# Performance work log

Hardware: AMD Instinct MI355X
Metric: run time of the kernel (lower is better)

## Reference

```python
"""Hybrid decoder block (parallel head groups, Hymba-style integration).

One residual layer over all SEQ positions, causal throughout:
  1. x += W_out( concat[ retention heads | stick-breaking heads ] )( RMSNorm(x) )
     A single combined input projection produces the columns of both head groups.
     - retention group (RetNet): rotary q/k, multi-scale per-head exponential decay,
       chunkwise-recurrent form (parallel inside 128-token chunks, recurrent state
       across chunks), per-head RMS group norm, swish output gate.
     - stick-breaking group: QK-norm, beta = sigmoid(q.k/sqrt(d)), weight
       beta[t,s] * prod_{s<j<t}(1-beta[t,j]) in log space, strictly causal,
       swept in 128-query blocks, no positional encoding.
  2. x += cross-attention (4 heads, QK-norm, softmax) into 256 memory tokens.
  3. x += squared-ReLU MLP (hidden 4*D_MODEL).
Inputs:  x (BATCH, SEQ, D_MODEL) f32, mem (BATCH, 256, D_MODEL) f32,
         positions (BATCH, SEQ) int32, per-layer weights stacked on a DEPTH axis.
Output:  (BATCH, SEQ, D_MODEL).
"""
import jax, jax.numpy as jnp
from jax import lax

D_MODEL = 1024
BATCH = 4
SEQ = 4096
DEPTH = 1

MEM_LEN = 256
RET_WIDTH = D_MODEL // 2
RET_HEADS = 4
RET_DK = RET_WIDTH // RET_HEADS
RET_DV = RET_WIDTH // RET_HEADS
SB_WIDTH = D_MODEL - RET_WIDTH
SB_HEADS = 8
SB_DH = SB_WIDTH // SB_HEADS
MIX_WIDTH = RET_WIDTH + SB_WIDTH
IN_COLS = 4 * RET_WIDTH + 3 * SB_WIDTH
X_HEADS = 4
X_DH = D_MODEL // X_HEADS
D_FF = 4 * D_MODEL
CHUNK = 128
Q_BLOCK = 128
ROPE_BASE = 10000.0
EPS = 1e-6


def rms_norm(t, gain):
    tf = t.astype(jnp.float32)
    return tf * lax.rsqrt(jnp.mean(tf * tf, axis=-1, keepdims=True) + EPS) * gain.astype(jnp.float32)


def split_heads(t, n_heads):
    b, s, _ = t.shape
    return t.reshape(b, s, n_heads, -1).transpose(0, 2, 1, 3)


def merge_heads(t):
    b, h, s, d = t.shape
    return t.transpose(0, 2, 1, 3).reshape(b, s, h * d)


def rotary(t, positions):
    d = t.shape[-1]
    inv_freq = ROPE_BASE ** (-jnp.arange(0, d, 2, dtype=jnp.float32) / d)
    ang = positions.astype(jnp.float32)[:, None, :, None] * inv_freq
    cos, sin = jnp.cos(ang), jnp.sin(ang)
    tf = t.astype(jnp.float32)
    t1, t2 = tf[..., : d // 2], tf[..., d // 2:]
    return jnp.concatenate([t1 * cos - t2 * sin, t2 * cos + t1 * sin], axis=-1)


def chunkwise_retention(q, k, v):
    b, h, s, dk = q.shape
    dv = v.shape[-1]
    n_chunks = s // CHUNK
    log_gamma = jnp.log1p(-(2.0 ** (-5.0 - jnp.arange(h, dtype=jnp.float32))))
    idx = jnp.arange(CHUNK, dtype=jnp.float32)
    rel = idx[:, None] - idx[None, :]
    causal = rel >= 0
    decay_in = jnp.where(causal, jnp.exp(log_gamma[:, None, None] * jnp.where(causal, rel, 0.0)), 0.0)
    q_decay = jnp.exp(log_gamma[:, None] * (idx + 1.0))
    k_decay = jnp.exp(log_gamma[:, None] * (CHUNK - 1.0 - idx))
    chunk_decay = jnp.exp(log_gamma * CHUNK)

    def to_chunks(t):
        return t.astype(jnp.float32).reshape(b, h, n_chunks, CHUNK, -1).transpose(2, 0, 1, 3, 4)

    qc, kc, vc = to_chunks(q), to_chunks(k), to_chunks(v)

    def step(state, inp):
        qi, ki, vi = inp
        scores = jnp.einsum('bhqd,bhkd->bhqk', qi, ki) * decay_in
        out = (jnp.einsum('bhqk,bhkv->bhqv', scores, vi)
               + jnp.einsum('bhqd,bhdv->bhqv', qi * q_decay[None, :, :, None], state))
        state = (state * chunk_decay[None, :, None, None]
                 + jnp.einsum('bhkd,bhkv->bhdv', ki * k_decay[None, :, :, None], vi))
        return state, out

    state0 = jnp.zeros((b, h, dk, dv), jnp.float32)
    _, out = lax.scan(step, state0, (qc, kc, vc))
    return out.transpose(1, 2, 0, 3, 4).reshape(b, h, s, dv)


def stick_breaking_attention(q, k, v):
    b, h, s, d = q.shape
    scale = d ** -0.5
    n_blocks = s // Q_BLOCK
    qb = q.astype(jnp.float32).reshape(b, h, n_blocks, Q_BLOCK, d).transpose(2, 0, 1, 3, 4)
    kf = k.astype(jnp.float32)
    vf = v.astype(jnp.float32)
    kpos = jnp.arange(s)

    def block(args):
        qi, start = args
        z = jnp.einsum('bhqd,bhkd->bhqk', qi, kf) * scale
        qpos = start + jnp.arange(Q_BLOCK)
        mask = kpos[None, :] < qpos[:, None]
        log_beta = jax.nn.log_sigmoid(z)
        log_one_minus = jnp.where(mask, jax.nn.log_sigmoid(-z), 0.0)
        tail = lax.cumsum(log_one_minus, axis=3, reverse=True) - log_one_minus
        w = jnp.where(mask, jnp.exp(log_beta + tail), 0.0)
        return jnp.einsum('bhqk,bhkd->bhqd', w, vf)

    starts = jnp.arange(n_blocks, dtype=jnp.int32) * Q_BLOCK
    out = lax.map(block, (qb, starts))
    return out.transpose(1, 2, 0, 3, 4).reshape(b, h, s, d)


def setup_inputs(seed: int = 0) -> dict:
    key = jax.random.key(seed)
    ks = jax.random.split(key, 20)

    def w(k, shape, fan_in):
        return jax.random.normal(k, shape, jnp.float32) * (fan_in ** -0.5)

    def gain(k, shape):
        return 1.0 + 0.02 * jax.random.normal(k, shape, jnp.float32)

    x = jax.random.normal(ks[0], (BATCH, SEQ, D_MODEL), jnp.float32)
    mem = jax.random.normal(ks[1], (BATCH, MEM_LEN, D_MODEL), jnp.float32)
    offset = jax.random.randint(ks[2], (BATCH,), 0, 1024, dtype=jnp.int32)
    positions = (offset[:, None] + jnp.arange(SEQ, dtype=jnp.int32)[None, :]).astype(jnp.int32)
    return {
        "x": x,
        "mem": mem,
        "positions": positions,
        "g_mix": gain(ks[3], (DEPTH, D_MODEL)),
        "w_in": w(ks[4], (DEPTH, D_MODEL, IN_COLS), D_MODEL),
        "ret_gn_g": gain(ks[5], (DEPTH, RET_HEADS, RET_DV)),
        "sb_q_g": gain(ks[6], (DEPTH, SB_HEADS, SB_DH)),
        "sb_k_g": gain(ks[7], (DEPTH, SB_HEADS, SB_DH)),
        "w_out": w(ks[8], (DEPTH, MIX_WIDTH, D_MODEL), MIX_WIDTH),
        "g_xattn": gain(ks[9], (DEPTH, D_MODEL)),
        "g_mem": gain(ks[10], (DEPTH, D_MODEL)),
        "w_xq": w(ks[11], (DEPTH, D_MODEL, D_MODEL), D_MODEL),
        "w_xkv": w(ks[12], (DEPTH, D_MODEL, 2 * D_MODEL), D_MODEL),
        "xq_g": gain(ks[13], (DEPTH, X_HEADS, X_DH)),
        "xk_g": gain(ks[14], (DEPTH, X_HEADS, X_DH)),
        "w_xo": w(ks[15], (DEPTH, D_MODEL, D_MODEL), D_MODEL),
        "g_mlp": gain(ks[16], (DEPTH, D_MODEL)),
        "w_up": w(ks[17], (DEPTH, D_MODEL, D_FF), D_MODEL),
        "w_down": w(ks[18], (DEPTH, D_FF, D_MODEL), D_FF),
    }


def reference(x, mem, positions, g_mix, w_in, ret_gn_g, sb_q_g, sb_k_g, w_out,
              g_xattn, g_mem, w_xq, w_xkv, xq_g, xk_g, w_xo, g_mlp, w_up, w_down):
    R, S = RET_WIDTH, SB_WIDTH
    for layer in range(DEPTH):
        h = rms_norm(x, g_mix[layer])
        proj = h @ w_in[layer].astype(jnp.float32)
        rq, rk, rv, rg, sq, sk, sv = jnp.split(
            proj, [R, 2 * R, 3 * R, 4 * R, 4 * R + S, 4 * R + 2 * S], axis=-1)

        rq = rotary(split_heads(rq, RET_HEADS), positions)
        rk = rotary(split_heads(rk, RET_HEADS), positions) * (RET_DK ** -0.5)
        ro = chunkwise_retention(rq, rk, split_heads(rv, RET_HEADS))
        ro = rms_norm(ro, ret_gn_g[layer][None, :, None, :])
        ro = merge_heads(ro) * jax.nn.silu(rg)

        sq = rms_norm(split_heads(sq, SB_HEADS), sb_q_g[layer][None, :, None, :])
        sk = rms_norm(split_heads(sk, SB_HEADS), sb_k_g[layer][None, :, None, :])
        so = merge_heads(stick_breaking_attention(sq, sk, split_heads(sv, SB_HEADS)))

        mix = jnp.concatenate([ro, so], axis=-1)
        x = x + (mix @ w_out[layer].astype(jnp.float32)).astype(x.dtype)

        hx = rms_norm(x, g_xattn[layer])
        m = rms_norm(mem, g_mem[layer])
        xq = rms_norm(split_heads(hx @ w_xq[layer].astype(jnp.float32), X_HEADS),
                      xq_g[layer][None, :, None, :])
        xk, xv = jnp.split(m @ w_xkv[layer].astype(jnp.float32), 2, axis=-1)
        xk = rms_norm(split_heads(xk, X_HEADS), xk_g[layer][None, :, None, :])
        xv = split_heads(xv, X_HEADS)
        scores = jnp.einsum('bhqd,bhkd->bhqk', xq, xk) * (X_DH ** -0.5)
        probs = jax.nn.softmax(scores, axis=-1)
        xo = merge_heads(jnp.einsum('bhqk,bhkd->bhqd', probs, xv))
        x = x + (xo @ w_xo[layer].astype(jnp.float32)).astype(x.dtype)

        hm = rms_norm(x, g_mlp[layer])
        up = jnp.square(jax.nn.relu(hm @ w_up[layer].astype(jnp.float32)))
        x = x + (up @ w_down[layer].astype(jnp.float32)).astype(x.dtype)
    return x
```

## Files before the change

kernel.hip:

```cpp
#include <hip/hip_runtime.h>
#include <stdint.h>
#include <cstdio>

#define LAS __attribute__((address_space(3)))
#define GAS __attribute__((address_space(1)))
typedef unsigned short bf16;
typedef short bf16x8 __attribute__((ext_vector_type(8)));
typedef float f32x4 __attribute__((ext_vector_type(4)));
typedef unsigned u32x4 __attribute__((ext_vector_type(4)));
typedef unsigned u32x2 __attribute__((ext_vector_type(2)));
typedef GAS unsigned gu32;

#ifndef MK_N_LAUNCHES
#define MK_N_LAUNCHES 1
#endif
constexpr int NPHASE = 11;
constexpr int NWAVES = 8, NTHR = 512;

constexpr int BATCH = 4, SEQ = 4096, DM = 1024, M = BATCH * SEQ;
constexpr int NIN = 3584, FF = 4096, MEML = 256, MROWS = BATCH * MEML;
constexpr int NPROJ = 2560, P_RQ = 0, P_RK = 512, P_RG = 1024, P_SQ = 1536, P_SK = 2048;
constexpr int NT = 1536, TC_RK = 0, TC_RV = 512, TC_SV = 1024;
constexpr float EPS = 1e-6f;

constexpr size_t MiB = 1u << 20;
constexpr size_t WS_CTL = 0, CTL_ZERO_BYTES = 64 * 1024;
constexpr size_t WS_WIN = 1 * MiB, WS_WOUT = 8 * MiB, WS_WXQ = 10 * MiB, WS_WXKV = 12 * MiB, WS_WXO = 16 * MiB, WS_WUP = 18 * MiB, WS_WDN = 26 * MiB;
constexpr size_t WS_RINV1 = 34 * MiB, WS_RINVM = 34 * MiB + 64 * 1024;
constexpr size_t WS_SSQ2 = 241 * MiB, WS_SSQ3 = 242 * MiB, WS_SSQQ = 243 * MiB;
constexpr size_t WS_MEMB = 35 * MiB, WS_MEMK = 37 * MiB, WS_MEMV = 39 * MiB;
constexpr size_t WS_ROPE = 41 * MiB;
constexpr size_t WS_XB = 49 * MiB, WS_MIX = 49 * MiB;
constexpr size_t WS_PROJ = 81 * MiB;
constexpr size_t WS_T = 161 * MiB;
constexpr size_t WS_KVS = 209 * MiB;
constexpr size_t WS_X1B = 81 * MiB, WS_XQ = 113 * MiB, WS_XO = 145 * MiB;
constexpr size_t WS_X2B = 193 * MiB;
constexpr size_t WS_HID = 49 * MiB;
constexpr size_t WS_END = 244 * MiB;

constexpr int LDS_BYTES = 147456;
constexpr int MISC_OFF = 144 * 1024 - 256;

__device__ const double INVF[64] = {1.0, 0.8659643233600653, 0.7498942093324559, 0.6493816315762113, 0.5623413251903491, 0.4869675251658631, 0.4216965034285822, 0.3651741272548377, 0.31622776601683794, 0.27384196342643613, 0.23713737056616552, 0.2053525026457146, 0.1778279410038923, 0.1539926526059492, 0.1333521432163324, 0.11547819846894582, 0.1, 0.08659643233600653, 0.07498942093324558, 0.06493816315762113, 0.05623413251903491, 0.04869675251658631, 0.042169650342858224, 0.03651741272548377, 0.03162277660168379, 0.027384196342643614, 0.023713737056616554, 0.02053525026457146, 0.01778279410038923, 0.01539926526059492, 0.01333521432163324, 0.011547819846894581, 0.01, 0.008659643233600654, 0.007498942093324558, 0.006493816315762113, 0.005623413251903491, 0.004869675251658631, 0.004216965034285823, 0.003651741272548377, 0.0031622776601683794, 0.0027384196342643613, 0.0023713737056616554, 0.002053525026457146, 0.0017782794100389228, 0.001539926526059492, 0.001333521432163324, 0.0011547819846894581, 0.001, 0.0008659643233600654, 0.0007498942093324559, 0.0006493816315762113, 0.0005623413251903491, 0.0004869675251658631, 0.00042169650342858224, 0.0003651741272548377, 0.00031622776601683794, 0.0002738419634264361, 0.00023713737056616554, 0.0002053525026457146, 0.00017782794100389227, 0.0001539926526059492, 0.0001333521432163324, 0.00011547819846894582};

__device__ __forceinline__ float bflo(unsigned u) { return __uint_as_float(u << 16); }
__device__ __forceinline__ float bfhi(unsigned u) { return __uint_as_float(u & 0xffff0000u); }
__device__ __forceinline__ float bf2f(bf16 v) { return __uint_as_float(((unsigned)v) << 16); }
__device__ __forceinline__ unsigned f2bf(float f) { unsigned u = __float_as_uint(f); return (u + 0x7fffu + ((u >> 16) & 1u)) >> 16; }
__device__ __forceinline__ unsigned pk2(float lo, float hi) { return f2bf(lo) | (f2bf(hi) << 16); }
__device__ __forceinline__ float wave_sum(float v) {
#pragma unroll
    for (int o = 1; o < 64; o <<= 1) v += __shfl_xor(v, o);
    return v;
}
__device__ __forceinline__ float wave_max(float v) {
#pragma unroll
    for (int o = 1; o < 64; o <<= 1) v = fmaxf(v, __shfl_xor(v, o));
    return v;
}
#define CBAR() asm volatile("" ::: "memory")
__device__ __forceinline__ float lg2gamma(int h) { return h == 0 ? -0.04580368961312479f : h == 1 ? -0.02272007650008353f : h == 2 ? -0.011315313227834146f : -0.005646563141142063f; }

#define XB_TMO      128
#define XB_XCNT(j)  (256  + 64 * (j))
#define XB_XSUB(j)  (1280 + 64 * (j))
#define XB_XGEN(j)  (2304 + 64 * (j))
#define XB_TOP      3328
#define XB_TOPGEN   3392
#define XCD_BAR_WORDS 3456
#define XB_SPIN_CAP (1u << 22)
__device__ __forceinline__ unsigned xb_ld(unsigned* p)              { return __hip_atomic_load(p, __ATOMIC_RELAXED, __HIP_MEMORY_SCOPE_AGENT); }
__device__ __forceinline__ unsigned xb_add(unsigned* p, unsigned v) { return __hip_atomic_fetch_add(p, v, __ATOMIC_RELAXED, __HIP_MEMORY_SCOPE_AGENT); }
__device__ __forceinline__ unsigned xb_xcc_id() { return (unsigned)__builtin_amdgcn_s_getreg((3 << 11) | 20) & 0xFu; }
#define XB_SPIN(cond, bar) do { unsigned _sp = 0; while (cond) { __builtin_amdgcn_s_sleep(1); \
    if ((++_sp & 255u) == 0u) { if (xb_ld(&(bar)[XB_TMO])) break; if (_sp > XB_SPIN_CAP) { atomicAdd(&(bar)[XB_TMO], 1u); break; } } } } while (0)
struct XcdBarrier { unsigned* bar; unsigned x; volatile LAS unsigned* st; };
__device__ __forceinline__ XcdBarrier xcd_barrier_post(unsigned* bar, volatile LAS unsigned* st) {
    XcdBarrier b; b.bar = bar; b.x = xb_xcc_id(); b.st = st;
    if (threadIdx.x == 0) (void)xb_add(&bar[XB_XCNT(b.x)], 1u);
    return b;
}
__device__ __forceinline__ void xcd_barrier_complete(unsigned* bar, unsigned x, unsigned& nloc, unsigned& nx) {
    const unsigned G = gridDim.x * gridDim.y * gridDim.z;
    unsigned sum, cnt, mine, sp = 0u;
    for (;;) {
        sum = 0u; cnt = 0u; mine = 0u;
#pragma unroll
        for (unsigned j = 0; j < 16; ++j) { const unsigned c = xb_ld(&bar[XB_XCNT(j)]); sum += c; cnt += (c > 0u) ? 1u : 0u; mine = (j == x) ? c : mine; }
        if (sum == G) break;
        __builtin_amdgcn_s_sleep(1);
        if ((++sp & 255u) == 0u) { if (xb_ld(&bar[XB_TMO])) break; if (sp > XB_SPIN_CAP) { atomicAdd(&bar[XB_TMO], 1u); break; } }
    }
    nloc = mine > 0u ? mine : 1u; nx = cnt > 0u ? cnt : 1u;
}
__device__ __forceinline__ void xcd_barrier(const XcdBarrier& b) {
    asm volatile("s_waitcnt vmcnt(0)" ::: "memory");
    __syncthreads();
    if (threadIdx.x == 0) {
        unsigned* bar = b.bar;
        __builtin_amdgcn_s_waitcnt(0);
        unsigned nloc = b.st[0], nx = b.st[1];
        if (nloc == 0u) { xcd_barrier_complete(bar, b.x, nloc, nx); b.st[0] = nloc; b.st[1] = nx; }
        const unsigned old = xb_add(&bar[XB_XSUB(b.x)], 1u);
        const unsigned gen = old / nloc;
        if (old + 1u == (gen + 1u) * nloc) {
            __builtin_amdgcn_fence(__ATOMIC_RELEASE, "agent");
            asm volatile("s_waitcnt vmcnt(0)" ::: "memory");
            const unsigned og = xb_add(&bar[XB_TOP], 1u);
            const unsigned tg = og / nx;
            if (og + 1u == (tg + 1u) * nx) xb_add(&bar[XB_TOPGEN], 1u);
            else XB_SPIN(xb_ld(&bar[XB_TOPGEN]) == tg, bar);
            __builtin_amdgcn_fence(__ATOMIC_ACQUIRE, "agent");
            xb_add(&bar[XB_XGEN(b.x)], 1u);
            asm volatile("s_waitcnt vmcnt(0)" ::: "memory");
        } else {
            XB_SPIN(xb_ld(&bar[XB_XGEN(b.x)]) == gen, bar);
            __builtin_amdgcn_fence(__ATOMIC_ACQUIRE, "agent");
            asm volatile("s_waitcnt vmcnt(0)" ::: "memory");
        }
    }
    __syncthreads();
}

struct Args { const void* in[19]; float* out; unsigned char* ws; int ph_lo, ph_hi, li, pad; };
struct Frame {
    LAS unsigned char* lds;
    int tid, lane, wave, G, bid;
    const float *x, *mem; const int* pos;
    const float *g_mix, *w_in, *ret_gn_g, *sb_q_g, *sb_k_g, *w_out, *g_xattn, *g_mem, *w_xq, *w_xkv, *xq_g, *xk_g, *w_xo, *g_mlp, *w_up, *w_down;
    float* out; unsigned char* ws;
};

__device__ __forceinline__ int inproj_src_col(int np) {
    const int pn = np >> 8, p = np & 255, seg = pn >> 1, half = pn & 1, bj = p >> 7, wc = (p >> 5) & 3, i = p & 31;
    if (seg <= 1) { const int h = 2 * half + bj, g = 4 * wc + (i >> 3), e = i & 7; return seg * 512 + h * 128 + (e < 4 ? 4 * g + e : 64 + 4 * g + e - 4); }
    if (seg == 4 || seg == 5) { const int head = 4 * half + wc; return seg * 512 + head * 64 + 32 * bj + i; }
    return np;
}
template <bool PERM_IN>
__device__ void conv_weight(const Frame& F, const float* W, const float* g, bf16* Wt, int K, int N) {
    LAS float* T = (LAS float*)F.lds;
    const int tk = K / 64, tn = N / 64, nt = tk * tn;
    for (int t = F.bid; t < nt; t += F.G) {
        const int k0 = (t / tn) * 64, n0 = (t % tn) * 64;
        __syncthreads();
#pragma unroll
        for (int i = 0; i < 2; ++i) {
            const int r = (F.tid >> 4) + 32 * i, c = (F.tid & 15) * 4;
            const int sc = PERM_IN ? inproj_src_col(n0 + c) : n0 + c;
            f32x4 v = *(const f32x4*)(W + (size_t)(k0 + r) * N + sc);
            const float gg = g ? g[k0 + r] : 1.f;
            T[r * 65 + c + 0] = v[0] * gg; T[r * 65 + c + 1] = v[1] * gg; T[r * 65 + c + 2] = v[2] * gg; T[r * 65 + c + 3] = v[3] * gg;
        }
        __syncthreads();
#pragma unroll
        for (int i = 0; i < 2; ++i) {
            const int n = (F.tid >> 4) + 32 * i, k = (F.tid & 15) * 4;
            u32x2 o; o[0] = pk2(T[(k + 0) * 65 + n], T[(k + 1) * 65 + n]); o[1] = pk2(T[(k + 2) * 65 + n], T[(k + 3) * 65 + n]);
            *(u32x2*)(Wt + (size_t)(n0 + n) * K + k0 + k) = o;
        }
    }
    __syncthreads();
}
__device__ void rows_prep(const Frame& F, const float* X, bf16* Xb, float* rinv, int rows) {
    const int gw = F.bid * NWAVES + F.wave, GW = F.G * NWAVES;
    for (int r = gw; r < rows; r += GW) {
        float ss = 0.f;
#pragma unroll
// ... 467 lines not shown
#pragma unroll
            for (int i = 0; i < 16; ++i) x[i] = 0.f;
#pragma unroll
            for (int s = 0; s < 4; ++s) x = MFMA32(kf[s], qf[s], x);
            const bool diag = (k0 == q0);
            f32x16 tt, ll;
#pragma unroll
            for (int i = 0; i < 16; ++i) {
                const int key = (i & 3) + 8 * (i >> 2) + 4 * hh;
                const bool valid = !diag || (key < r);
                const float t = x[i] * c1;
                const float l = __builtin_amdgcn_logf(1.f + __builtin_amdgcn_exp2f(t));
                tt[i] = valid ? t : -1e30f; ll[i] = valid ? l : 0.f;
            }
            float gt[4], pt[4];
#pragma unroll
            for (int g = 0; g < 4; ++g) {
                ll[4 * g + 2] += ll[4 * g + 3]; ll[4 * g + 1] += ll[4 * g + 2]; ll[4 * g] += ll[4 * g + 1];
                gt[g] = ll[4 * g]; pt[g] = __shfl_xor(gt[g], 32);
            }
            const float T0 = gt[0] + pt[0], T1 = gt[1] + pt[1], T2 = gt[2] + pt[2], T3 = gt[3] + pt[3];
            const float R2 = T3, R1 = R2 + T2, R0 = R1 + T1;
            float bs[4];
            bs[0] = carry + R0 + (hh == 0 ? pt[0] : 0.f); bs[1] = carry + R1 + (hh == 0 ? pt[1] : 0.f);
            bs[2] = carry + R2 + (hh == 0 ? pt[2] : 0.f); bs[3] = carry + (hh == 0 ? pt[3] : 0.f);
            carry += R0 + T0;
#pragma unroll
            for (int i = 0; i < 16; ++i) x[i] = __builtin_amdgcn_exp2f(tt[i] - (bs[i >> 2] + ll[i]));
#pragma unroll
            for (int ks = 0; ks < 2; ++ks) {
                const bf16x8 pf = pack8(x[8 * ks], x[8 * ks + 1], x[8 * ks + 2], x[8 * ks + 3], x[8 * ks + 4], x[8 * ks + 5], x[8 * ks + 6], x[8 * ks + 7]);
                u32x4 v0; v0[0] = vl[0][ks][0][0]; v0[1] = vl[0][ks][0][1]; v0[2] = vl[0][ks][1][0]; v0[3] = vl[0][ks][1][1];
                u32x4 v1; v1[0] = vl[1][ks][0][0]; v1[1] = vl[1][ks][0][1]; v1[2] = vl[1][ks][1][0]; v1[3] = vl[1][ks][1][1];
                o0 = MFMA32(pf, __builtin_bit_cast(bf16x8, v0), o0);
                o1 = MFMA32(pf, __builtin_bit_cast(bf16x8, v1), o1);
            }
            if (__all(carry > thresh)) break;
        }
        bf16* op = mix + ((size_t)b * SEQ + q0 + 4 * hh) * DM + 512 + hd * 64 + r;
#pragma unroll
        for (int i = 0; i < 16; ++i) {
            const int qr = (i & 3) + 8 * (i >> 2);
            op[(size_t)qr * DM] = (bf16)f2bf(o0[i]);
            op[(size_t)qr * DM + 32] = (bf16)f2bf(o1[i]);
        }
    }
}
__device__ void ret_kv(const Frame& F, const bf16* T, float* KVs) {
    const int lane = F.lane, r = lane & 31, hh = lane >> 5, mt = F.wave >> 1, nt0 = (F.wave & 1) * 2;
    for (int u = F.bid; u < BATCH * 4 * 32; u += F.G) {
        const int c = u & 31, h = (u >> 5) & 3, b = u >> 7, s0 = c * 128;
        const bf16* vp = T + ((size_t)b * NT + TC_RV + h * 128 + 32 * mt + r) * SEQ + s0 + 8 * hh;
        const bf16* kp0 = T + ((size_t)b * NT + TC_RK + h * 128 + 32 * nt0 + r) * SEQ + s0 + 8 * hh;
        const bf16* kp1 = kp0 + (size_t)32 * SEQ;
        f32x16 a0, a1;
#pragma unroll
        for (int i = 0; i < 16; ++i) { a0[i] = 0.f; a1[i] = 0.f; }
#pragma unroll
        for (int ks = 0; ks < 8; ++ks) {
            const bf16x8 vf = *(const bf16x8*)(vp + 16 * ks), k0f = *(const bf16x8*)(kp0 + 16 * ks), k1f = *(const bf16x8*)(kp1 + 16 * ks);
            a0 = MFMA32(vf, k0f, a0); a1 = MFMA32(vf, k1f, a1);
        }
        const float g128 = __builtin_amdgcn_exp2f(128.f * lg2gamma(h));
        float* op = KVs + (size_t)u * 16384 + (size_t)(32 * mt + 4 * hh) * 128 + 32 * nt0 + r;
#pragma unroll
        for (int i = 0; i < 16; ++i) { const int row = (i & 3) + 8 * (i >> 2); op[row * 128] = a0[i] * g128; op[row * 128 + 32] = a1[i] * g128; }
    }
}
__device__ void ret_scan(const Frame& F, float* KVs, int wb, int nwb) {
    for (int it = (F.bid - wb) * NTHR + F.tid; it < 16 * 4096; it += nwb * NTHR) {
        const int bh = it >> 12, e4 = (it & 4095) * 4;
        const float g128 = __builtin_amdgcn_exp2f(128.f * lg2gamma(bh & 3));
        float* p = KVs + (size_t)bh * 32 * 16384 + e4;
        f32x4 st = (f32x4){0.f, 0.f, 0.f, 0.f};
#pragma unroll 1
        for (int cb = 0; cb < 4; ++cb) {
            f32x4 t[8];
#pragma unroll
            for (int c = 0; c < 8; ++c) t[c] = *(const f32x4*)(p + (size_t)(cb * 8 + c) * 16384);
#pragma unroll
            for (int c = 0; c < 8; ++c) { *(f32x4*)(p + (size_t)(cb * 8 + c) * 16384) = st; st = st * g128 + t[c]; }
        }
    }
}
__device__ void ret_out(const Frame& F, const bf16* proj, const bf16* T, const float* KVs, bf16* mix) {
    const int lane = F.lane, r = lane & 31, hh = lane >> 5;
    const int gw = F.bid * NWAVES + F.wave, GW = F.G * NWAVES;
    for (int wu = gw; wu < BATCH * 4 * 32 * 4; wu += GW) {
        const int u = wu >> 2, wq = wu & 3, c = u & 31, h = (u >> 5) & 3, b = u >> 7;
        const int q0 = c * 128 + 32 * wq;
        bf16x8 qf[8];
        {
            const bf16* qp = proj + ((size_t)b * SEQ + q0 + r) * NPROJ + P_RQ + h * 128 + 8 * hh;
#pragma unroll
            for (int s = 0; s < 8; ++s) qf[s] = *(const bf16x8*)(qp + 16 * s);
        }
        f32x16 o[4];
#pragma unroll
        for (int n = 0; n < 4; ++n)
#pragma unroll
            for (int i = 0; i < 16; ++i) o[n][i] = 0.f;
        {
            const float* sp = KVs + (size_t)u * 16384 + (size_t)r * 128 + 8 * hh;
#pragma unroll
            for (int n = 0; n < 4; ++n)
#pragma unroll
                for (int ks = 0; ks < 8; ++ks) {
                    const f32x4 lo = *(const f32x4*)(sp + n * 32 * 128 + 16 * ks), hi = *(const f32x4*)(sp + n * 32 * 128 + 16 * ks + 4);
                    o[n] = MFMA32(qf[ks], pack8(lo[0], lo[1], lo[2], lo[3], hi[0], hi[1], hi[2], hi[3]), o[n]);
                }
        }
        for (int kt = 0; kt <= wq; ++kt) {
            const int k0 = c * 128 + 32 * kt;
            f32x16 x;
#pragma unroll
            for (int i = 0; i < 16; ++i) x[i] = 0.f;
            {
                const bf16* kp = proj + ((size_t)b * SEQ + k0 + r) * NPROJ + P_RK + h * 128 + 8 * hh;
#pragma unroll
                for (int s = 0; s < 8; ++s) x = MFMA32(*(const bf16x8*)(kp + 16 * s), qf[s], x);
            }
            if (kt == wq) {
#pragma unroll
                for (int i = 0; i < 16; ++i) { const int key = (i & 3) + 8 * (i >> 2) + 4 * hh; x[i] = (key <= r) ? x[i] : 0.f; }
            }
#pragma unroll
            for (int ks = 0; ks < 2; ++ks) {
                const bf16x8 pf = pack8(x[8 * ks], x[8 * ks + 1], x[8 * ks + 2], x[8 * ks + 3], x[8 * ks + 4], x[8 * ks + 5], x[8 * ks + 6], x[8 * ks + 7]);
#pragma unroll
                for (int n = 0; n < 4; ++n) {
                    const bf16* vp = T + ((size_t)b * NT + TC_RV + h * 128 + 32 * n + r) * SEQ + k0 + 16 * ks + 4 * hh;
                    const u32x2 lo = *(const u32x2*)(vp), hi = *(const u32x2*)(vp + 8);
                    u32x4 vv; vv[0] = lo[0]; vv[1] = lo[1]; vv[2] = hi[0]; vv[3] = hi[1];
                    o[n] = MFMA32(pf, __builtin_bit_cast(bf16x8, vv), o[n]);
                }
            }
        }
#pragma unroll
        for (int i = 0; i < 16; ++i) {
            float ss = o[0][i] * o[0][i] + o[1][i] * o[1][i] + o[2][i] * o[2][i] + o[3][i] * o[3][i];
            ss += __shfl_xor(ss, 1); ss += __shfl_xor(ss, 2); ss += __shfl_xor(ss, 4); ss += __shfl_xor(ss, 8); ss += __shfl_xor(ss, 16);
            const float inv = rsqrtf(ss * (1.f / 128.f) + EPS);
            const size_t row = (size_t)b * SEQ + q0 + (i & 3) + 8 * (i >> 2) + 4 * hh;
#pragma unroll
            for (int n = 0; n < 4; ++n) {
                const int dv = h * 128 + 32 * n + r;
                const float g = bf2f(proj[row * NPROJ + P_RG + dv]);
                const float val = o[n][i] * inv * F.ret_gn_g[dv] * (g / (1.f + __expf(-g)));
                mix[row * DM + dv] = (bf16)f2bf(val);
            }
        }
    }
}
__device__ void xattn_mfma(const Frame& F, const bf16* xq, const float* ssqq, const bf16* memk, const bf16* memvT, bf16* xo) {
    const int lane = F.lane, r = lane & 31, hh = lane >> 5;
    LAS bf16* qs = (LAS bf16*)(F.lds + F.wave * 16896);
    const int gw = F.bid * NWAVES + F.wave, GW = F.G * NWAVES;
    for (int wu = gw; wu < BATCH * 4 * 128; wu += GW) {
        const int qb = wu & 127, h = (wu >> 7) & 3, b = wu >> 9, q0 = qb * 32;
        CBAR();
#pragma unroll
        for (int i = 0; i < 16; ++i) {
            const int id = i * 64 + lane, row = id >> 5, ch = id & 31;
            const size_t grow = (size_t)b * SEQ + q0 + row;
            const u32x4 v = *(const u32x4*)(xq + grow * DM + h * 256 + ch * 8);
            const f32x4 pq = *(const f32x4*)(ssqq + grow * 16 + h * 4);
            const float sc = rsqrtf(((pq[0] + pq[1]) + (pq[2] + pq[3])) * (1.f / 256.f) + EPS) * 0.09016844005556021f;
            const f32x4 g0 = *(const f32x4*)(F.xq_g + h * 256 + ch * 8), g1 = *(const f32x4*)(F.xq_g + h * 256 + ch * 8 + 4);
            u32x4 w;
            w[0] = pk2(bflo(v[0]) * sc * g0[0], bfhi(v[0]) * sc * g0[1]); w[1] = pk2(bflo(v[1]) * sc * g0[2], bfhi(v[1]) * sc * g0[3]);
            w[2] = pk2(bflo(v[2]) * sc * g1[0], bfhi(v[2]) * sc * g1[1]); w[3] = pk2(bflo(v[3]) * sc * g1[2], bfhi(v[3]) * sc * g1[3]);
            *(LAS u32x4*)(qs + row * 264 + ch * 8) = w;
        }
        CBAR();
        f32x16 o[8];
#pragma unroll
        for (int n = 0; n < 8; ++n)
#pragma unroll
            for (int i = 0; i < 16; ++i) o[n][i] = 0.f;
        float m = 0.f, l = 0.f;
        const bf16* vbase = memvT + ((size_t)(b * 4 + h) * 256 + r) * MEML + 4 * hh;
        for (int kt = 0; kt < 8; ++kt) {
            const int k0 = kt * 32;
            f32x16 x;
#pragma unroll
            for (int i = 0; i < 16; ++i) x[i] = 0.f;
            {
                const bf16* kp = memk + ((size_t)b * MEML + k0 + r) * DM + h * 256 + 8 * hh;
#pragma unroll
                for (int sg = 0; sg < 4; ++sg) {
#pragma unroll
                    for (int s = 4 * sg; s < 4 * sg + 4; ++s) x = MFMA32(*(const bf16x8*)(kp + 16 * s), *(LAS bf16x8*)(qs + r * 264 + 16 * s + 8 * hh), x);
                    __builtin_amdgcn_sched_barrier(0);
                }
            }
            float tmax = x[0];
#pragma unroll
            for (int i = 1; i < 16; ++i) tmax = fmaxf(tmax, x[i]);
            tmax = fmaxf(tmax, __shfl_xor(tmax, 32));
            if (kt == 0) m = tmax;
            else if (__any(tmax > m + 8.f)) {
                const float mn = fmaxf(m, tmax), alpha = __builtin_amdgcn_exp2f(m - mn);
                m = mn; l *= alpha;
#pragma unroll
                for (int i = 0; i < 16; ++i) {
                    const float ai = __shfl(alpha, (i & 3) + 8 * (i >> 2) + 4 * hh);
#pragma unroll
                    for (int n = 0; n < 8; ++n) o[n][i] *= ai;
                }
            }
            float ps = 0.f;
#pragma unroll
            for (int i = 0; i < 16; ++i) { x[i] = __builtin_amdgcn_exp2f(x[i] - m); ps += x[i]; }
            ps += __shfl_xor(ps, 32);
            l += ps;
#pragma unroll
            for (int ks = 0; ks < 2; ++ks) {
                const bf16x8 pf = pack8(x[8 * ks], x[8 * ks + 1], x[8 * ks + 2], x[8 * ks + 3], x[8 * ks + 4], x[8 * ks + 5], x[8 * ks + 6], x[8 * ks + 7]);
#pragma unroll
                for (int ng = 0; ng < 2; ++ng) {
#pragma unroll
                    for (int n = 4 * ng; n < 4 * ng + 4; ++n) {
                        const bf16* vp = vbase + (size_t)(32 * n) * MEML + k0 + 16 * ks;
                        const u32x2 lo = *(const u32x2*)(vp), hi = *(const u32x2*)(vp + 8);
                        u32x4 vv; vv[0] = lo[0]; vv[1] = lo[1]; vv[2] = hi[0]; vv[3] = hi[1];
                        o[n] = MFMA32(pf, __builtin_bit_cast(bf16x8, vv), o[n]);
                    }
                    __builtin_amdgcn_sched_barrier(0);
                }
            }
        }
        const float linv = 1.f / l;
#pragma unroll
        for (int i = 0; i < 16; ++i) {
            const int qr = (i & 3) + 8 * (i >> 2) + 4 * hh;
            const float li = __shfl(linv, qr);
            bf16* op = xo + ((size_t)b * SEQ + q0 + qr) * DM + h * 256 + r;
#pragma unroll
            for (int n = 0; n < 8; ++n) op[32 * n] = (bf16)f2bf(o[n][i] * li);
        }
    }
}

__global__ void __launch_bounds__(NTHR, 2) fwd_kernel(Args args) {
    extern __shared__ __attribute__((aligned(16))) unsigned char lds_raw[];
    Frame F;
    F.lds = (LAS unsigned char*)lds_raw;
    F.tid = threadIdx.x; F.lane = F.tid & 63; F.wave = __builtin_amdgcn_readfirstlane(F.tid >> 6);
    F.G = gridDim.x; F.bid = blockIdx.x;
    F.x = (const float*)args.in[0]; F.mem = (const float*)args.in[1]; F.pos = (const int*)args.in[2];
    F.g_mix = (const float*)args.in[3]; F.w_in = (const float*)args.in[4]; F.ret_gn_g = (const float*)args.in[5];
    F.sb_q_g = (const float*)args.in[6]; F.sb_k_g = (const float*)args.in[7]; F.w_out = (const float*)args.in[8];
    F.g_xattn = (const float*)args.in[9]; F.g_mem = (const float*)args.in[10]; F.w_xq = (const float*)args.in[11];
    F.w_xkv = (const float*)args.in[12]; F.xq_g = (const float*)args.in[13]; F.xk_g = (const float*)args.in[14];
    F.w_xo = (const float*)args.in[15]; F.g_mlp = (const float*)args.in[16]; F.w_up = (const float*)args.in[17]; F.w_down = (const float*)args.in[18];
    F.out = args.out; F.ws = args.ws;
    unsigned char* ws = args.ws;
    volatile LAS unsigned* MISC = (volatile LAS unsigned*)(F.lds + MISC_OFF);
    if (F.tid < 64) MISC[F.tid] = 0u;
    __syncthreads();
    XcdBarrier bar; bar.bar = (unsigned*)(ws + WS_CTL) + 1024 + args.li * 4096; bar.x = 0; bar.st = nullptr;
    if (MK_N_LAUNCHES != NPHASE) bar = xcd_barrier_post(bar.bar, MISC + 8);
#define GRID_BAR() do { if (MK_N_LAUNCHES != NPHASE) xcd_barrier(bar); } while (0)
    const int lo = args.ph_lo, hi = args.ph_hi;
#define IN(k) (lo <= (k) && (k) < hi)
#define BOTH(k) (IN(k) && IN((k) + 1))

    bf16* Wt_in = (bf16*)(ws + WS_WIN); bf16* Wt_out = (bf16*)(ws + WS_WOUT); bf16* Wt_xq = (bf16*)(ws + WS_WXQ); bf16* Wt_xkv = (bf16*)(ws + WS_WXKV);
    bf16* Wt_xo = (bf16*)(ws + WS_WXO); bf16* Wt_up = (bf16*)(ws + WS_WUP); bf16* Wt_dn = (bf16*)(ws + WS_WDN);
    float* rinv1 = (float*)(ws + WS_RINV1); float* rinvm = (float*)(ws + WS_RINVM); float* ssq2 = (float*)(ws + WS_SSQ2); float* ssq3 = (float*)(ws + WS_SSQ3); float* ssqq = (float*)(ws + WS_SSQQ);
    bf16* memb = (bf16*)(ws + WS_MEMB); bf16* memk = (bf16*)(ws + WS_MEMK); bf16* memvT = (bf16*)(ws + WS_MEMV);
    float2* cs = (float2*)(ws + WS_ROPE);
    bf16* xb = (bf16*)(ws + WS_XB); bf16* mix = (bf16*)(ws + WS_MIX); bf16* proj = (bf16*)(ws + WS_PROJ);
    bf16* x1b = (bf16*)(ws + WS_X1B); bf16* xq = (bf16*)(ws + WS_XQ); bf16* xo = (bf16*)(ws + WS_XO); bf16* x2b = (bf16*)(ws + WS_X2B); bf16* hid = (bf16*)(ws + WS_HID); bf16* T = (bf16*)(ws + WS_T); float* KVs = (float*)(ws + WS_KVS);

    if (IN(0)) {
        conv_weight<true>(F, F.w_in, F.g_mix, Wt_in, DM, NIN);
        conv_weight<false>(F, F.w_out, nullptr, Wt_out, DM, DM);
        conv_weight<false>(F, F.w_xq, F.g_xattn, Wt_xq, DM, DM);
        conv_weight<false>(F, F.w_xkv, F.g_mem, Wt_xkv, DM, 2 * DM);
        conv_weight<false>(F, F.w_xo, nullptr, Wt_xo, DM, DM);
        conv_weight<false>(F, F.w_up, F.g_mlp, Wt_up, DM, FF);
        conv_weight<false>(F, F.w_down, nullptr, Wt_dn, FF, DM);
        rows_prep(F, F.x, xb, rinv1, M);
        rows_prep(F, F.mem, memb, rinvm, MROWS);
        rope_table(F, cs);
        if (BOTH(0)) GRID_BAR();
    }
    if (IN(1)) {
        { EpiInProj E{proj, rinv1, cs, F.sb_q_g, F.sb_k_g, T}; gemm_big(F, xb, Wt_in, NIN, DM, E); }
        if (BOTH(1)) GRID_BAR();
    }
    if (IN(2)) {
        ret_kv(F, T, KVs);
        sb_mfma(F, proj, T, mix);
        if (BOTH(2)) GRID_BAR();
    }
    if (IN(3)) {
        const int nmk = (F.G > 128) ? 64 : 0;
        if (nmk == 0 || F.bid < nmk) { Frame Fm = F; if (nmk) Fm.G = nmk; EpiMemKV E{memk, memvT, rinvm, F.xk_g}; gemm_phase_v1(Fm, memb, Wt_xkv, MROWS, 2 * DM, DM, E); }
        if (nmk == 0 || F.bid >= nmk) ret_scan(F, KVs, nmk, F.G - nmk);
        if (BOTH(3)) GRID_BAR();
    }
    if (IN(4)) {
        ret_out(F, proj, T, KVs, mix);
        if (BOTH(4)) GRID_BAR();
    }
    if (IN(5)) {
        EpiResid E{F.x, F.out, x1b, ssq2}; gemm_big(F, mix, Wt_out, DM, DM, E);
        if (BOTH(5)) GRID_BAR();
    }
    if (IN(6)) {
        EpiXQ E{xq, ssq2, ssqq}; gemm_big(F, x1b, Wt_xq, DM, DM, E);
        if (BOTH(6)) GRID_BAR();
    }
    if (IN(7)) {
        xattn_mfma(F, xq, ssqq, memk, memvT, xo);
        if (BOTH(7)) GRID_BAR();
    }
    if (IN(8)) {
        EpiResid E{F.out, F.out, x2b, ssq3}; gemm_big(F, xo, Wt_xo, DM, DM, E);
        if (BOTH(8)) GRID_BAR();
    }
    if (IN(9)) {
        EpiUp E{hid, ssq3}; gemm_big(F, x2b, Wt_up, FF, DM, E);
        if (BOTH(9)) GRID_BAR();
    }
    if (IN(10)) {
        EpiDown E{F.out}; gemm_big(F, hid, Wt_dn, DM, FF, E);
    }
#undef IN
#undef BOTH
}

extern "C" void kernel_launch(void* const* d_in, const int* in_sizes, int n_in, void* d_out, int out_size, void* d_ws, size_t ws_size, hipStream_t stream) {
    static int grid = 0;
    if (grid == 0) {
        if (n_in != 19 || in_sizes[0] != M * DM || out_size != M * DM || ws_size < WS_END) { fprintf(stderr, "kernel_launch: unexpected shapes (n_in %d, in0 %d, out %d, ws %zu); nothing launched\n", n_in, n_in > 0 ? in_sizes[0] : -1, out_size, ws_size); grid = -1; return; }
        int dev = 0, cus = 0, per_cu = 0;
        if (hipGetDevice(&dev) != hipSuccess || hipDeviceGetAttribute(&cus, hipDeviceAttributeMultiprocessorCount, dev) != hipSuccess) { grid = -1; return; }
        if (hipFuncSetAttribute((const void*)fwd_kernel, hipFuncAttributeMaxDynamicSharedMemorySize, LDS_BYTES) != hipSuccess) { fprintf(stderr, "kernel_launch: hipFuncSetAttribute failed\n"); grid = -1; return; }
        if (hipOccupancyMaxActiveBlocksPerMultiprocessor(&per_cu, (const void*)fwd_kernel, NTHR, LDS_BYTES) != hipSuccess || per_cu < 1) fprintf(stderr, "kernel_launch: occupancy query reports %d per CU\n", per_cu);
        (void)hipGetLastError();
        grid = cus;
    }
    if (grid < 0) return;
    (void)hipMemsetAsync((char*)d_ws + WS_CTL, 0, CTL_ZERO_BYTES, stream);
    Args a{};
    for (int i = 0; i < 19; ++i) a.in[i] = d_in[i];
    a.out = (float*)d_out; a.ws = (unsigned char*)d_ws;
    for (int li = 0; li < MK_N_LAUNCHES; ++li) {
        a.ph_lo = (MK_N_LAUNCHES == NPHASE) ? li : 0; a.ph_hi = (MK_N_LAUNCHES == NPHASE) ? li + 1 : NPHASE; a.li = li; a.pad = 0;
        hipLaunchKernelGGL(fwd_kernel, dim3(grid), dim3(NTHR), LDS_BYTES, stream, a);
    }
}
```

Before: 883.4 us.

## Share memory K/V tiles across waves in LDS for cross-attention

```diff
diff --git a/kernel.hip b/kernel.hip
--- a/kernel.hip
+++ b/kernel.hip
@@ -15,6 +15,9 @@
 #define MK_N_LAUNCHES 1
 #endif
 constexpr int NPHASE = 11;
+#ifndef PROBE_MASK
+#define PROBE_MASK 0
+#endif
 constexpr int NWAVES = 8, NTHR = 512;
 
 constexpr int BATCH = 4, SEQ = 4096, DM = 1024, M = BATCH * SEQ;
@@ -788,48 +791,47 @@
         }
     }
 }
+constexpr int XK_ROW = 528, XV_ROW = 80, XV_OFF = 32 * XK_ROW, XBUF = XV_OFF + 256 * XV_ROW;
 __device__ void xattn_mfma(const Frame& F, const bf16* xq, const float* ssqq, const bf16* memk, const bf16* memvT, bf16* xo) {
-    const int lane = F.lane, r = lane & 31, hh = lane >> 5;
-    LAS bf16* qs = (LAS bf16*)(F.lds + F.wave * 16896);
-    const int gw = F.bid * NWAVES + F.wave, GW = F.G * NWAVES;
-    for (int wu = gw; wu < BATCH * 4 * 128; wu += GW) {
-        const int qb = wu & 127, h = (wu >> 7) & 3, b = wu >> 9, q0 = qb * 32;
-        CBAR();
-#pragma unroll
-        for (int i = 0; i < 16; ++i) {
-            const int id = i * 64 + lane, row = id >> 5, ch = id & 31;
-            const size_t grow = (size_t)b * SEQ + q0 + row;
-            const u32x4 v = *(const u32x4*)(xq + grow * DM + h * 256 + ch * 8);
+    const int tid = F.tid, lane = F.lane, r = lane & 31, hh = lane >> 5, qg = F.wave >> 1, dh = F.wave & 1;
+    const int kr = (r & ~12) | ((r & 4) << 1) | ((r & 8) >> 1);
+    for (int u = F.bid; u < BATCH * 4 * 32; u += F.G) {
+        const int qblk = u & 31, h = (u >> 5) & 3, b = u >> 7, q0 = qblk * 128 + 32 * qg;
+        const bf16* kg = memk + ((size_t)b * MEML + (tid >> 5)) * DM + h * 256 + (tid & 31) * 8;
+        const bf16* vg = memvT + ((size_t)(b * 4 + h) * 256 + (tid >> 2)) * MEML + (tid & 3) * 8;
+        const int kl = (tid >> 5) * XK_ROW + (tid & 31) * 16, vl = XV_OFF + (tid >> 2) * XV_ROW + (tid & 3) * 16;
+        u32x4 sk0 = *(const u32x4*)(kg), sk1 = *(const u32x4*)(kg + (size_t)16 * DM), sv0 = *(const u32x4*)(vg), sv1 = *(const u32x4*)(vg + (size_t)128 * MEML);
+        bf16x8 qf[16];
+        {
+            const size_t grow = (size_t)b * SEQ + q0 + r;
             const f32x4 pq = *(const f32x4*)(ssqq + grow * 16 + h * 4);
             const float sc = rsqrtf(((pq[0] + pq[1]) + (pq[2] + pq[3])) * (1.f / 256.f) + EPS) * 0.09016844005556021f;
-            const f32x4 g0 = *(const f32x4*)(F.xq_g + h * 256 + ch * 8), g1 = *(const f32x4*)(F.xq_g + h * 256 + ch * 8 + 4);
-            u32x4 w;
-            w[0] = pk2(bflo(v[0]) * sc * g0[0], bfhi(v[0]) * sc * g0[1]); w[1] = pk2(bflo(v[1]) * sc * g0[2], bfhi(v[1]) * sc * g0[3]);
-            w[2] = pk2(bflo(v[2]) * sc * g1[0], bfhi(v[2]) * sc * g1[1]); w[3] = pk2(bflo(v[3]) * sc * g1[2], bfhi(v[3]) * sc * g1[3]);
-            *(LAS u32x4*)(qs + row * 264 + ch * 8) = w;
-        }
-        CBAR();
-        f32x16 o[8];
-#pragma unroll
-        for (int n = 0; n < 8; ++n)
+            const bf16* qp = xq + grow * DM + h * 256 + 8 * hh;
+            const float* gp = F.xq_g + h * 256 + 8 * hh;
+#pragma unroll
+            for (int s = 0; s < 16; ++s) {
+                const u32x4 v = *(const u32x4*)(qp + 16 * s);
+                const f32x4 g0 = *(const f32x4*)(gp + 16 * s), g1 = *(const f32x4*)(gp + 16 * s + 4);
+                qf[s] = pack8(bflo(v[0]) * sc * g0[0], bfhi(v[0]) * sc * g0[1], bflo(v[1]) * sc * g0[2], bfhi(v[1]) * sc * g0[3],
+                              bflo(v[2]) * sc * g1[0], bfhi(v[2]) * sc * g1[1], bflo(v[3]) * sc * g1[2], bfhi(v[3]) * sc * g1[3]);
+            }
+        }
+        *(LAS u32x4*)(F.lds + kl) = sk0; *(LAS u32x4*)(F.lds + kl + 16 * XK_ROW) = sk1; *(LAS u32x4*)(F.lds + vl) = sv0; *(LAS u32x4*)(F.lds + vl + 128 * XV_ROW) = sv1;
+        __syncthreads();
+        f32x16 o[4];
+#pragma unroll
+        for (int n = 0; n < 4; ++n)
 #pragma unroll
             for (int i = 0; i < 16; ++i) o[n][i] = 0.f;
         float m = 0.f, l = 0.f;
-        const bf16* vbase = memvT + ((size_t)(b * 4 + h) * 256 + r) * MEML + 4 * hh;
         for (int kt = 0; kt < 8; ++kt) {
-            const int k0 = kt * 32;
+            LAS unsigned char* buf = F.lds + (kt & 1) * XBUF;
+            if (kt < 7) { sk0 = *(const u32x4*)(kg + (size_t)(kt + 1) * 32 * DM); sk1 = *(const u32x4*)(kg + (size_t)((kt + 1) * 32 + 16) * DM); sv0 = *(const u32x4*)(vg + (kt + 1) * 32); sv1 = *(const u32x4*)(vg + (size_t)128 * MEML + (kt + 1) * 32); }
             f32x16 x;
 #pragma unroll
             for (int i = 0; i < 16; ++i) x[i] = 0.f;
-            {
-                const bf16* kp = memk + ((size_t)b * MEML + k0 + r) * DM + h * 256 + 8 * hh;
-#pragma unroll
-                for (int sg = 0; sg < 4; ++sg) {
-#pragma unroll
-                    for (int s = 4 * sg; s < 4 * sg + 4; ++s) x = MFMA32(*(const bf16x8*)(kp + 16 * s), *(LAS bf16x8*)(qs + r * 264 + 16 * s + 8 * hh), x);
-                    __builtin_amdgcn_sched_barrier(0);
-                }
-            }
+#pragma unroll
+            for (int s = 0; s < 16; ++s) x = MFMA32(*(LAS bf16x8*)(buf + kr * XK_ROW + 32 * s + 16 * hh), qf[s], x);
             float tmax = x[0];
 #pragma unroll
             for (int i = 1; i < 16; ++i) tmax = fmaxf(tmax, x[i]);
@@ -842,7 +844,7 @@
                 for (int i = 0; i < 16; ++i) {
                     const float ai = __shfl(alpha, (i & 3) + 8 * (i >> 2) + 4 * hh);
 #pragma unroll
-                    for (int n = 0; n < 8; ++n) o[n][i] *= ai;
+                    for (int n = 0; n < 4; ++n) o[n][i] *= ai;
                 }
             }
             float ps = 0.f;
@@ -854,26 +856,23 @@
             for (int ks = 0; ks < 2; ++ks) {
                 const bf16x8 pf = pack8(x[8 * ks], x[8 * ks + 1], x[8 * ks + 2], x[8 * ks + 3], x[8 * ks + 4], x[8 * ks + 5], x[8 * ks + 6], x[8 * ks + 7]);
 #pragma unroll
-                for (int ng = 0; ng < 2; ++ng) {
-#pragma unroll
-                    for (int n = 4 * ng; n < 4 * ng + 4; ++n) {
-                        const bf16* vp = vbase + (size_t)(32 * n) * MEML + k0 + 16 * ks;
-                        const u32x2 lo = *(const u32x2*)(vp), hi = *(const u32x2*)(vp + 8);
-                        u32x4 vv; vv[0] = lo[0]; vv[1] = lo[1]; vv[2] = hi[0]; vv[3] = hi[1];
-                        o[n] = MFMA32(pf, __builtin_bit_cast(bf16x8, vv), o[n]);
-                    }
-                    __builtin_amdgcn_sched_barrier(0);
-                }
-            }
+                for (int n = 0; n < 4; ++n)
+                    o[n] = MFMA32(pf, *(LAS bf16x8*)(buf + XV_OFF + (32 * (4 * dh + n) + r) * XV_ROW + 32 * ks + 16 * hh), o[n]);
+            }
+            if (kt < 7) {
+                LAS unsigned char* nb = F.lds + ((kt + 1) & 1) * XBUF;
+                *(LAS u32x4*)(nb + kl) = sk0; *(LAS u32x4*)(nb + kl + 16 * XK_ROW) = sk1; *(LAS u32x4*)(nb + vl) = sv0; *(LAS u32x4*)(nb + vl + 128 * XV_ROW) = sv1;
+            }
+            __syncthreads();
         }
         const float linv = 1.f / l;
 #pragma unroll
         for (int i = 0; i < 16; ++i) {
             const int qr = (i & 3) + 8 * (i >> 2) + 4 * hh;
             const float li = __shfl(linv, qr);
-            bf16* op = xo + ((size_t)b * SEQ + q0 + qr) * DM + h * 256 + r;
-#pragma unroll
-            for (int n = 0; n < 8; ++n) op[32 * n] = (bf16)f2bf(o[n][i] * li);
+            bf16* op = xo + ((size_t)b * SEQ + q0 + qr) * DM + h * 256 + 128 * dh + r;
+#pragma unroll
+            for (int n = 0; n < 4; ++n) op[32 * n] = (bf16)f2bf(o[n][i] * li);
         }
     }
 }
@@ -911,59 +910,103 @@
     bf16* x1b = (bf16*)(ws + WS_X1B); bf16* xq = (bf16*)(ws + WS_XQ); bf16* xo = (bf16*)(ws + WS_XO); bf16* x2b = (bf16*)(ws + WS_X2B); bf16* hid = (bf16*)(ws + WS_HID); bf16* T = (bf16*)(ws + WS_T); float* KVs = (float*)(ws + WS_KVS);
 
     if (IN(0)) {
-        conv_weight<true>(F, F.w_in, F.g_mix, Wt_in, DM, NIN);
-        conv_weight<false>(F, F.w_out, nullptr, Wt_out, DM, DM);
-        conv_weight<false>(F, F.w_xq, F.g_xattn, Wt_xq, DM, DM);
-        conv_weight<false>(F, F.w_xkv, F.g_mem, Wt_xkv, DM, 2 * DM);
-        conv_weight<false>(F, F.w_xo, nullptr, Wt_xo, DM, DM);
-        conv_weight<false>(F, F.w_up, F.g_mlp, Wt_up, DM, FF);
-        conv_weight<false>(F, F.w_down, nullptr, Wt_dn, FF, DM);
-        rows_prep(F, F.x, xb, rinv1, M);
-        rows_prep(F, F.mem, memb, rinvm, MROWS);
-        rope_table(F, cs);
+#pragma nounroll
+        for (int rep = 0; rep < (((PROBE_MASK >> 0) & 1) ? 2 : 1); ++rep) {
+            if (rep) GRID_BAR();
+            conv_weight<true>(F, F.w_in, F.g_mix, Wt_in, DM, NIN);
+            conv_weight<false>(F, F.w_out, nullptr, Wt_out, DM, DM);
+            conv_weight<false>(F, F.w_xq, F.g_xattn, Wt_xq, DM, DM);
+            conv_weight<false>(F, F.w_xkv, F.g_mem, Wt_xkv, DM, 2 * DM);
+            conv_weight<false>(F, F.w_xo, nullptr, Wt_xo, DM, DM);
+            conv_weight<false>(F, F.w_up, F.g_mlp, Wt_up, DM, FF);
+            conv_weight<false>(F, F.w_down, nullptr, Wt_dn, FF, DM);
+            rows_prep(F, F.x, xb, rinv1, M);
+            rows_prep(F, F.mem, memb, rinvm, MROWS);
+            rope_table(F, cs);
+        }
         if (BOTH(0)) GRID_BAR();
     }
     if (IN(1)) {
-        { EpiInProj E{proj, rinv1, cs, F.sb_q_g, F.sb_k_g, T}; gemm_big(F, xb, Wt_in, NIN, DM, E); }
+#pragma nounroll
+        for (int rep = 0; rep < (((PROBE_MASK >> 1) & 1) ? 2 : 1); ++rep) {
+            if (rep) GRID_BAR();
+            { EpiInProj E{proj, rinv1, cs, F.sb_q_g, F.sb_k_g, T}; gemm_big(F, xb, Wt_in, NIN, DM, E); }
+        }
         if (BOTH(1)) GRID_BAR();
     }
     if (IN(2)) {
-        ret_kv(F, T, KVs);
-        sb_mfma(F, proj, T, mix);
+#pragma nounroll
+        for (int rep = 0; rep < (((PROBE_MASK >> 2) & 1) ? 2 : 1); ++rep) {
+            if (rep) GRID_BAR();
+            ret_kv(F, T, KVs);
+            sb_mfma(F, proj, T, mix);
+        }
         if (BOTH(2)) GRID_BAR();
     }
     if (IN(3)) {
-        const int nmk = (F.G > 128) ? 64 : 0;
-        if (nmk == 0 || F.bid < nmk) { Frame Fm = F; if (nmk) Fm.G = nmk; EpiMemKV E{memk, memvT, rinvm, F.xk_g}; gemm_phase_v1(Fm, memb, Wt_xkv, MROWS, 2 * DM, DM, E); }
-        if (nmk == 0 || F.bid >= nmk) ret_scan(F, KVs, nmk, F.G - nmk);
+#pragma nounroll
+        for (int rep = 0; rep < (((PROBE_MASK >> 3) & 1) ? 2 : 1); ++rep) {
+            if (rep) GRID_BAR();
+            const int nmk = (F.G > 128) ? 64 : 0;
+            if (nmk == 0 || F.bid < nmk) { Frame Fm = F; if (nmk) Fm.G = nmk; EpiMemKV E{memk, memvT, rinvm, F.xk_g}; gemm_phase_v1(Fm, memb, Wt_xkv, MROWS, 2 * DM, DM, E); }
+            if (nmk == 0 || F.bid >= nmk) ret_scan(F, KVs, nmk, F.G - nmk);
+        }
         if (BOTH(3)) GRID_BAR();
     }
     if (IN(4)) {
-        ret_out(F, proj, T, KVs, mix);
+#pragma nounroll
+        for (int rep = 0; rep < (((PROBE_MASK >> 4) & 1) ? 2 : 1); ++rep) {
+            if (rep) GRID_BAR();
+            ret_out(F, proj, T, KVs, mix);
+        }
         if (BOTH(4)) GRID_BAR();
     }
     if (IN(5)) {
-        EpiResid E{F.x, F.out, x1b, ssq2}; gemm_big(F, mix, Wt_out, DM, DM, E);
+#pragma nounroll
+        for (int rep = 0; rep < (((PROBE_MASK >> 5) & 1) ? 2 : 1); ++rep) {
+            if (rep) GRID_BAR();
+            EpiResid E{F.x, F.out, x1b, ssq2}; gemm_big(F, mix, Wt_out, DM, DM, E);
+        }
         if (BOTH(5)) GRID_BAR();
     }
     if (IN(6)) {
-        EpiXQ E{xq, ssq2, ssqq}; gemm_big(F, x1b, Wt_xq, DM, DM, E);
+#pragma nounroll
+        for (int rep = 0; rep < (((PROBE_MASK >> 6) & 1) ? 2 : 1); ++rep) {
+            if (rep) GRID_BAR();
+            EpiXQ E{xq, ssq2, ssqq}; gemm_big(F, x1b, Wt_xq, DM, DM, E);
+        }
         if (BOTH(6)) GRID_BAR();
     }
     if (IN(7)) {
-        xattn_mfma(F, xq, ssqq, memk, memvT, xo);
+#pragma nounroll
+        for (int rep = 0; rep < (((PROBE_MASK >> 7) & 1) ? 2 : 1); ++rep) {
+            if (rep) GRID_BAR();
+            xattn_mfma(F, xq, ssqq, memk, memvT, xo);
+        }
         if (BOTH(7)) GRID_BAR();
     }
     if (IN(8)) {
-        EpiResid E{F.out, F.out, x2b, ssq3}; gemm_big(F, xo, Wt_xo, DM, DM, E);
+#pragma nounroll
+        for (int rep = 0; rep < (((PROBE_MASK >> 8) & 1) ? 2 : 1); ++rep) {
+            if (rep) GRID_BAR();
+            EpiResid E{F.out, F.out, x2b, ssq3}; gemm_big(F, xo, Wt_xo, DM, DM, E);
+        }
         if (BOTH(8)) GRID_BAR();
     }
     if (IN(9)) {
-        EpiUp E{hid, ssq3}; gemm_big(F, x2b, Wt_up, FF, DM, E);
+#pragma nounroll
+        for (int rep = 0; rep < (((PROBE_MASK >> 9) & 1) ? 2 : 1); ++rep) {
+            if (rep) GRID_BAR();
+            EpiUp E{hid, ssq3}; gemm_big(F, x2b, Wt_up, FF, DM, E);
+        }
         if (BOTH(9)) GRID_BAR();
     }
     if (IN(10)) {
-        EpiDown E{F.out}; gemm_big(F, hid, Wt_dn, DM, FF, E);
+#pragma nounroll
+        for (int rep = 0; rep < (((PROBE_MASK >> 10) & 1) ? 2 : 1); ++rep) {
+            if (rep) GRID_BAR();
+            EpiDown E{F.out}; gemm_big(F, hid, Wt_dn, DM, FF, E);
+        }
     }
 #undef IN
 #undef BOTH
```

New measurement: 830.1 us. -6.0%, faster.
